# Kernel tuning notes

Hardware: AMD Instinct MI355X
Metric: run time of the kernel (lower is better)

Reference implementation:

```python
"""One inference step of a 1-layer hybrid streaming encoder (Griffin-style parallel branches).

Layer (per layer l < DEPTH):
  xn = RMSNorm(x)
  [x_rnn | x_pool | gate_logits] = xn @ w_in        (one combined input projection)
  branch A: causal depthwise conv (width 4) -> RG-LRU (block-diagonal gates, per-token scan)
  branch B: multi-scale causal trailing-mean pooling (windows 2,4,8,16 on 4 channel groups),
            minus the token, per-group linear map, per-channel scale
  merged = sigmoid(g_A) * (A @ w_br_lru) + sigmoid(g_B) * (B @ w_br_pool)
  x = x + merged @ w_out
  x = x + ConvFFN(RMSNorm(x))    (up-projection -> causal depthwise conv width 3 -> GeGLU -> down)
final RMSNorm.

Inputs:
  x_prompt (BATCH, SEQ, D_MODEL)           first SEQ frames of new streams (positions 0..SEQ-1)
  x_sample (DEC_BATCH, DEC_SEQ, D_MODEL)   next frames of running streams (positions PAST_LEN..)
  state_lru_h    (DEPTH, DEC_BATCH, D_RNN)                 RG-LRU hidden state
  state_lru_conv (DEPTH, DEC_BATCH, LRU_CONV-1, D_RNN)     last 3 RG-LRU conv input rows
  state_pool     (DEPTH, DEC_BATCH, POOL_HIST, D_POOL)     last 15 pooling input rows
  state_ffn_conv (DEPTH, DEC_BATCH, FFN_CONV-1, 2*D_FF)    last 2 up-projected FFN rows
  followed by the weights (leading DEPTH axis per layer, norm_final shared).
Output tuple:
  (y_prompt (BATCH, SEQ, D_MODEL), y_sample (DEC_BATCH, DEC_SEQ, D_MODEL),
   new_lru_h_prompt (DEPTH, BATCH, D_RNN), new_lru_conv_prompt (DEPTH, BATCH, 3, D_RNN),
   new_pool_prompt (DEPTH, BATCH, 15, D_POOL), new_ffn_conv_prompt (DEPTH, BATCH, 2, 2*D_FF),
   new_lru_h_sample (DEPTH, DEC_BATCH, D_RNN), new_lru_conv_sample (DEPTH, DEC_BATCH, 3, D_RNN),
   new_pool_sample (DEPTH, DEC_BATCH, 15, D_POOL), new_ffn_conv_sample (DEPTH, DEC_BATCH, 2, 2*D_FF))
"""
import jax, jax.numpy as jnp
from jax import lax

D_MODEL = 1024
BATCH = 8
SEQ = 4096
DEPTH = 1
DEC_BATCH = 16
DEC_SEQ = 16
PAST_LEN = 2048

D_RNN = D_MODEL
N_LRU_BLOCKS = 16
LRU_BLOCK = D_RNN // N_LRU_BLOCKS
LRU_CONV = 4
LRU_C = 8.0
D_POOL = D_MODEL
POOL_WINDOWS = (2, 4, 8, 16)
N_POOL_GROUPS = len(POOL_WINDOWS)
POOL_GROUP = D_POOL // N_POOL_GROUPS
POOL_HIST = max(POOL_WINDOWS) - 1
N_BRANCH = 2
D_IN = D_RNN + D_POOL + N_BRANCH * D_MODEL
D_FF = 3 * D_MODEL
FFN_CONV = 3
EPS = 1e-6


def rmsnorm(x, g):
    xf = x.astype(jnp.float32)
    y = xf * lax.rsqrt(jnp.mean(xf * xf, axis=-1, keepdims=True) + EPS)
    return (y * g.astype(jnp.float32)).astype(x.dtype)


def causal_dwconv(x, prev, w, b):
    width = w.shape[0]
    t_len = x.shape[1]
    buf = jnp.concatenate([prev.astype(x.dtype), x], axis=1)
    y = buf[:, 0:t_len] * w[0]
    for k in range(1, width):
        y = y + buf[:, k:k + t_len] * w[k]
    return y + b, buf[:, -(width - 1):]


def rg_lru(u, h0, w_a, b_a, w_x, b_x, lam):
    bsz, t_len, _ = u.shape
    ub = u.reshape(bsz, t_len, N_LRU_BLOCKS, LRU_BLOCK)
    r = jax.nn.sigmoid(jnp.einsum('btnc,ncd->btnd', ub, w_a).reshape(bsz, t_len, D_RNN) + b_a)
    i = jax.nn.sigmoid(jnp.einsum('btnc,ncd->btnd', ub, w_x).reshape(bsz, t_len, D_RNN) + b_x)
    log_a = (-LRU_C * r.astype(jnp.float32)) * jax.nn.softplus(-lam.astype(jnp.float32))
    a = jnp.exp(log_a)
    mult = jnp.sqrt(-jnp.expm1(2.0 * log_a))
    b = mult * (i * u).astype(jnp.float32)
    b = b.at[:, 0].add(a[:, 0] * h0.astype(jnp.float32))

    def combine(left, right):
        a1, b1 = left
        a2, b2 = right
        return a1 * a2, a2 * b1 + b2

    _, h = lax.associative_scan(combine, (a, b), axis=1)
    return h.astype(u.dtype), h[:, -1]


def multiscale_pool(p, prev, offset, w_pool, scale):
    bsz, t_len, _ = p.shape
    buf = jnp.concatenate([prev.astype(p.dtype), p], axis=1)
    buf_f = buf.astype(jnp.float32)
    cs = jnp.concatenate([jnp.zeros((bsz, 1, D_POOL), jnp.float32), jnp.cumsum(buf_f, axis=1)], axis=1)
    end = cs[:, POOL_HIST + 1:]
    pos = offset + jnp.arange(t_len)
    outs = []
    for g, w in enumerate(POOL_WINDOWS):
        sl = slice(g * POOL_GROUP, (g + 1) * POOL_GROUP)
        start = POOL_HIST + 1 - w
        s = end[..., sl] - cs[:, start:start + t_len, sl]
        cnt = jnp.minimum(pos + 1, w).astype(jnp.float32)[None, :, None]
        outs.append(s / cnt)
    pooled = (jnp.concatenate(outs, axis=-1) - p.astype(jnp.float32)).astype(p.dtype)
    pooled = pooled.reshape(bsz, t_len, N_POOL_GROUPS, POOL_GROUP)
    y = jnp.einsum('btgc,gcd->btgd', pooled, w_pool).reshape(bsz, t_len, D_POOL) * scale
    return y, buf[:, -POOL_HIST:]


def conv_ffn(xn, prev, w_up, w_conv, b_conv, w_down):
    h = xn @ w_up
    h, new_buf = causal_dwconv(h, prev, w_conv, b_conv)
    g, v = h[..., :D_FF], h[..., D_FF:]
    return (jax.nn.gelu(g) * v) @ w_down, new_buf


def trunk_layer(x, h0, lru_buf, pool_buf, ffn_buf, offset,
                norm_mix, w_in, conv_lru_w, conv_lru_b, w_ra, b_ra, w_ix, b_ix, lru_lambda,
                w_pool, pool_scale, w_br_lru, w_br_pool, w_out,
                norm_ffn, w_up, conv_ffn_w, conv_ffn_b, w_down):
    bsz, t_len, _ = x.shape
    xn = rmsnorm(x, norm_mix)
    z = xn @ w_in
    x_rnn = z[..., :D_RNN]
    x_pool = z[..., D_RNN:D_RNN + D_POOL]
    gate_logits = z[..., D_RNN + D_POOL:].reshape(bsz, t_len, N_BRANCH, D_MODEL)
    u, new_lru_buf = causal_dwconv(x_rnn, lru_buf, conv_lru_w, conv_lru_b)
    h, h_last = rg_lru(u, h0, w_ra, b_ra, w_ix, b_ix, lru_lambda)
    pp, new_pool_buf = multiscale_pool(x_pool, pool_buf, offset, w_pool, pool_scale)
    gates = jax.nn.sigmoid(gate_logits)
    merged = gates[:, :, 0] * (h @ w_br_lru) + gates[:, :, 1] * (pp @ w_br_pool)
    x = x + merged @ w_out
    f, new_ffn_buf = conv_ffn(rmsnorm(x, norm_ffn), ffn_buf, w_up, conv_ffn_w, conv_ffn_b, w_down)
    x = x + f
    return x, h_last, new_lru_buf, new_pool_buf, new_ffn_buf


def run_stack(x, st_h, st_lru, st_pool, st_ffn, offset, layer_w, norm_final):
    hs, lrus, pools, ffns = [], [], [], []
    for l in range(DEPTH):
        x, h_last, lb, pb, fb = trunk_layer(x, st_h[l], st_lru[l], st_pool[l], st_ffn[l], offset,
                                           *[w[l] for w in layer_w])
        hs.append(h_last)
        lrus.append(lb)
        pools.append(pb)
        ffns.append(fb)
    return (rmsnorm(x, norm_final), jnp.stack(hs), jnp.stack(lrus), jnp.stack(pools), jnp.stack(ffns))


def setup_inputs(seed: int = 0) -> dict:
    key = jax.random.key(seed)
    ks = jax.random.split(key, 32)

    def nrm(k, shape, scale):
        return jax.random.normal(k, shape, jnp.float32) * scale

    u_lam = jax.random.uniform(ks[12], (DEPTH, D_RNN), jnp.float32, 0.9, 0.999)
    return {
        'x_prompt': nrm(ks[0], (BATCH, SEQ, D_MODEL), 1.0),
        'x_sample': nrm(ks[1], (DEC_BATCH, DEC_SEQ, D_MODEL), 1.0),
        'state_lru_h': nrm(ks[2], (DEPTH, DEC_BATCH, D_RNN), 0.5),
        'state_lru_conv': nrm(ks[3], (DEPTH, DEC_BATCH, LRU_CONV - 1, D_RNN), 1.0),
        'state_pool': nrm(ks[4], (DEPTH, DEC_BATCH, POOL_HIST, D_POOL), 1.0),
        'state_ffn_conv': nrm(ks[5], (DEPTH, DEC_BATCH, FFN_CONV - 1, 2 * D_FF), 1.0),
        'norm_mix': 1.0 + nrm(ks[6], (DEPTH, D_MODEL), 0.02),
        'w_in': nrm(ks[7], (DEPTH, D_MODEL, D_IN), D_MODEL ** -0.5),
        'conv_lru_w': nrm(ks[8], (DEPTH, LRU_CONV, D_RNN), 0.5),
        'conv_lru_b': nrm(ks[9], (DEPTH, D_RNN), 0.02),
        'w_ra': nrm(ks[10], (DEPTH, N_LRU_BLOCKS, LRU_BLOCK, LRU_BLOCK), LRU_BLOCK ** -0.5),
        'b_ra': nrm(ks[11], (DEPTH, D_RNN), 0.02),
        'w_ix': nrm(ks[13], (DEPTH, N_LRU_BLOCKS, LRU_BLOCK, LRU_BLOCK), LRU_BLOCK ** -0.5),
        'b_ix': nrm(ks[14], (DEPTH, D_RNN), 0.02),
        'lru_lambda': jnp.log(u_lam) - jnp.log1p(-u_lam),
        'w_pool': nrm(ks[15], (DEPTH, N_POOL_GROUPS, POOL_GROUP, POOL_GROUP), POOL_GROUP ** -0.5),
        'pool_scale': 1.0 + nrm(ks[16], (DEPTH, D_POOL), 0.02),
        'w_br_lru': nrm(ks[17], (DEPTH, D_RNN, D_MODEL), D_RNN ** -0.5),
        'w_br_pool': nrm(ks[18], (DEPTH, D_POOL, D_MODEL), D_POOL ** -0.5),
        'w_out': nrm(ks[19], (DEPTH, D_MODEL, D_MODEL), D_MODEL ** -0.5),
        'norm_ffn': 1.0 + nrm(ks[20], (DEPTH, D_MODEL), 0.02),
        'w_up': nrm(ks[21], (DEPTH, D_MODEL, 2 * D_FF), D_MODEL ** -0.5),
        'conv_ffn_w': nrm(ks[22], (DEPTH, FFN_CONV, 2 * D_FF), 0.5),
        'conv_ffn_b': nrm(ks[23], (DEPTH, 2 * D_FF), 0.02),
        'w_down': nrm(ks[24], (DEPTH, D_FF, D_MODEL), D_FF ** -0.5),
        'norm_final': 1.0 + nrm(ks[25], (D_MODEL,), 0.02),
    }


def reference(x_prompt, x_sample, state_lru_h, state_lru_conv, state_pool, state_ffn_conv,
              norm_mix, w_in, conv_lru_w, conv_lru_b, w_ra, b_ra, w_ix, b_ix, lru_lambda,
              w_pool, pool_scale, w_br_lru, w_br_pool, w_out,
              norm_ffn, w_up, conv_ffn_w, conv_ffn_b, w_down, norm_final):
    layer_w = (norm_mix, w_in, conv_lru_w, conv_lru_b, w_ra, b_ra, w_ix, b_ix, lru_lambda,
               w_pool, pool_scale, w_br_lru, w_br_pool, w_out,
               norm_ffn, w_up, conv_ffn_w, conv_ffn_b, w_down)
    dt = x_prompt.dtype
    p_h0 = jnp.zeros((DEPTH, BATCH, D_RNN), jnp.float32)
    p_lru0 = jnp.zeros((DEPTH, BATCH, LRU_CONV - 1, D_RNN), dt)
    p_pool0 = jnp.zeros((DEPTH, BATCH, POOL_HIST, D_POOL), dt)
    p_ffn0 = jnp.zeros((DEPTH, BATCH, FFN_CONV - 1, 2 * D_FF), dt)
    y_prompt, p_h, p_lru, p_pool, p_ffn = run_stack(x_prompt, p_h0, p_lru0, p_pool0, p_ffn0, 0,
                                                    layer_w, norm_final)
    y_sample, s_h, s_lru, s_pool, s_ffn = run_stack(x_sample, state_lru_h, state_lru_conv, state_pool,
                                                    state_ffn_conv, PAST_LEN, layer_w, norm_final)
    return (y_prompt, y_sample, p_h, p_lru, p_pool, p_ffn, s_h, s_lru, s_pool, s_ffn)
```

## Files before the change

kernel.hip:

```cpp
#include <hip/hip_runtime.h>
#include <cstdio>
#include <cstdint>
#define MK_ONE_LAUNCH 1
namespace pg8 {
#define PG8_LAS __attribute__((address_space(3)))
typedef unsigned short bf16_t;
typedef short bf16x8 __attribute__((ext_vector_type(8)));
typedef float f32x4 __attribute__((ext_vector_type(4)));
typedef unsigned u32x4 __attribute__((ext_vector_type(4)));
typedef unsigned u32x2 __attribute__((ext_vector_type(2)));
constexpr int BM = 256, BK = 64, HALF = 128, HTB = HALF * BK * 2  , STAGE_BYTES = 8 * HTB, NXCD = 8, WGM = 8;

__host__ __device__ __forceinline__ int lds_byte(int r, int c) { const int st = (r >> 4) * 2 + (c >> 5), rr = r & 15, cc = c & 31, ob = rr * 64 + cc * 2; return st * 1024 + (ob ^ (((ob >> 9) & 1) << 5)); }
__host__ __device__ __forceinline__ void stage_rc(int b, int& R, int& C) { const int st = b / 1024, sb = b % 1024, swz = sb ^ (((sb >> 9) & 1) << 5); R = (st >> 1) * 16 + swz / 64; C = (st & 1) * 32 + (swz % 64) / 2; }
__host__ __device__ __forceinline__ int perm32(int rho) { const int n = rho >> 4, i = rho & 15; return 8 * (i >> 2) + 4 * n + (i & 3); }
__host__ __device__ __forceinline__ int amap_row(int R) { return 128 * (R >> 6) + 8 * (R & 15) + ((R >> 4) & 3); }

struct Unit { int pm, pn; };
struct Gemm { const bf16_t* A; const bf16_t* Bt; int K, lda, ldb; };

struct StaticOrder {
    int nM, nN, nwg, G, c;
    __host__ __device__ void init(int M, int N, int G_, int c_) { nM = M / BM; nN = N / BM; nwg = nM * nN; G = G_; c = c_; }
    __host__ __device__ bool next(int i, Unit& u) const {
// ... 334 lines not shown
    const bf16* G; bf16* MG;
    template <int NA, int NB> __device__ __forceinline__ void mid(f32x4 (&acc)[NA][NB][4][2], const Unit& u, int rowoff, int coloff, int wr, int wc, int fr, int fq) const {
        int pm_ = u.pm, pn_ = u.pn; asm volatile("" : "+s"(pm_), "+s"(pn_));
        const int row0 = pm_ * 256 + rowoff + wr * 64 + fr, col0 = pn_ * 256 + coloff + wc * 32 + 8 * fq;
#pragma unroll
        for (int ai = 0; ai < NA; ++ai)
#pragma unroll
            for (int m = 0; m < 4; ++m) { const size_t row = (size_t)(row0 + ai * 128 + m * 16);
#pragma unroll
                for (int bj = 0; bj < NB; ++bj) { const int col = col0 + bj * 128;
                    const v4u ga = *(const v4u*)(G + row * 2048 + col), gb = *(const v4u*)(G + row * 2048 + 1024 + col);
                    const float a_[8] = {bflo(ga.x), bfhi(ga.x), bflo(ga.y), bfhi(ga.y), bflo(ga.z), bfhi(ga.z), bflo(ga.w), bfhi(ga.w)};
                    const float b_[8] = {bflo(gb.x), bfhi(gb.x), bflo(gb.y), bfhi(gb.y), bflo(gb.z), bfhi(gb.z), bflo(gb.w), bfhi(gb.w)};
#pragma unroll
                    for (int e = 0; e < 4; ++e) { acc[ai][bj][m][0][e] *= a_[e] * __builtin_amdgcn_rcpf(fmaxf(b_[e], 1e-30f)); acc[ai][bj][m][1][e] *= a_[4 + e] * __builtin_amdgcn_rcpf(fmaxf(b_[4 + e], 1e-30f)); } } }
    }
    template <int NA, int NB> __device__ __forceinline__ void run(f32x4 (&acc)[NA][NB][4][2], const Unit& u, int rowoff, int coloff, int wr, int wc, int fr, int fq) const {
        const int row0 = u.pm * 256 + rowoff + wr * 64 + fr, col0 = u.pn * 256 + coloff + wc * 32 + 8 * fq;
#pragma unroll
        for (int ai = 0; ai < NA; ++ai)
#pragma unroll
            for (int m = 0; m < 4; ++m) { const size_t row = (size_t)(row0 + ai * 128 + m * 16);
#pragma unroll
                for (int bj = 0; bj < NB; ++bj) { const int col = col0 + bj * 128;
                    const v4u gw = *(const v4u*)(G + row * 2048 + 1024 + col);
                    const f32x4 g0 = {bflo(gw.x), bfhi(gw.x), bflo(gw.y), bfhi(gw.y)}, g1 = {bflo(gw.z), bfhi(gw.z), bflo(gw.w), bfhi(gw.w)};
                    const f32x4 v0 = acc[ai][bj][m][0] * g0, v1 = acc[ai][bj][m][1] * g1;
                    v4u w; w.x = pg8::cvt_pk_bf16(v0[0], v0[1]); w.y = pg8::cvt_pk_bf16(v0[2], v0[3]); w.z = pg8::cvt_pk_bf16(v1[0], v1[1]); w.w = pg8::cvt_pk_bf16(v1[2], v1[3]);
                    *(v4u*)(MG + row * 1024 + col) = w; } }
    }
};
template <bool DOWN> struct EpiRes {
    static constexpr bool PERM = true, AMAP = false, MID = false;
    const float* xp; const float* xs; float* Y; bf16* XG2; const float* g2; float* SSQ;
    template <int NA, int NB> __device__ __forceinline__ void run(f32x4 (&acc)[NA][NB][4][2], const Unit& u, int rowoff, int coloff, int wr, int wc, int fr, int fq) const {
        const int row0 = u.pm * 256 + rowoff + wr * 64 + fr, col0 = u.pn * 256 + coloff + wc * 32 + 8 * fq;
        const float* xb = DOWN ? (const float*)Y : (u.pm < STILE ? xp : xs - (size_t)MP * DM);
        f32x4 gg[NB][2];
        if (!DOWN) {
#pragma unroll
            for (int bj = 0; bj < NB; ++bj) { gg[bj][0] = *(const f32x4*)(g2 + col0 + bj * 128); gg[bj][1] = *(const f32x4*)(g2 + col0 + bj * 128 + 4); } }
#pragma unroll
        for (int ai = 0; ai < NA; ++ai)
#pragma unroll
            for (int m = 0; m < 4; ++m) { const size_t row = (size_t)(row0 + ai * 128 + m * 16);
#pragma unroll
                for (int bj = 0; bj < NB; ++bj) { const size_t off = row * 1024 + col0 + bj * 128;
                    f32x4 v0 = acc[ai][bj][m][0] + *(const f32x4*)(xb + off), v1 = acc[ai][bj][m][1] + *(const f32x4*)(xb + off + 4);
                    *(f32x4*)(Y + off) = v0; *(f32x4*)(Y + off + 4) = v1;
                    float s = (v0[0] * v0[0] + v0[1] * v0[1]) + (v0[2] * v0[2] + v0[3] * v0[3]) + (v1[0] * v1[0] + v1[1] * v1[1]) + (v1[2] * v1[2] + v1[3] * v1[3]);
                    if (!DOWN) { v0 *= gg[bj][0]; v1 *= gg[bj][1];
                        v4u w; w.x = pg8::cvt_pk_bf16(v0[0], v0[1]); w.y = pg8::cvt_pk_bf16(v0[2], v0[3]); w.z = pg8::cvt_pk_bf16(v1[0], v1[1]); w.w = pg8::cvt_pk_bf16(v1[2], v1[3]);
                        *(v4u*)(XG2 + off) = w; }
                    s += __shfl_xor(s, 16); s += __shfl_xor(s, 32);
                    if (fq == 0) SSQ[row * 32 + u.pn * 8 + ((coloff >> 7) + bj) * 4 + wc] = s; } }
    }
};
__device__ __forceinline__ float row_rs(const float* SSQ, size_t row) {
    const f32x4* q = (const f32x4*)(SSQ + row * 32); float s = 0.f;
#pragma unroll
    for (int k = 0; k < 8; ++k) { const f32x4 a = q[k]; s += (a[0] + a[1]) + (a[2] + a[3]); }
    return 1.0f / sqrtf(s * (1.f / DM) + EPS);
}
struct EpiFinal {
    static constexpr bool PERM = true, AMAP = false, MID = false;
    float* Y; const float* gf; float* XS; unsigned* cnt; unsigned* tmo;
    template <int NA, int NB> __device__ __forceinline__ void run(f32x4 (&acc)[NA][NB][4][2], const Unit& u, int rowoff, int coloff, int wr, int wc, int fr, int fq) const {
        const int row0 = u.pm * 256 + rowoff + wr * 64 + fr, col0 = u.pn * 256 + coloff + wc * 32 + 8 * fq;
#pragma unroll
        for (int ai = 0; ai < NA; ++ai)
#pragma unroll
            for (int m = 0; m < 4; ++m) { const size_t row = (size_t)(row0 + ai * 128 + m * 16);
#pragma unroll
                for (int bj = 0; bj < NB; ++bj) { const size_t off = row * 1024 + col0 + bj * 128;
                    acc[ai][bj][m][0] += *(const f32x4*)(Y + off); acc[ai][bj][m][1] += *(const f32x4*)(Y + off + 4);
                    const f32x4 v0 = acc[ai][bj][m][0], v1 = acc[ai][bj][m][1];
                    float s = (v0[0] * v0[0] + v0[1] * v0[1]) + (v0[2] * v0[2] + v0[3] * v0[3]) + (v1[0] * v1[0] + v1[1] * v1[1]) + (v1[2] * v1[2] + v1[3] * v1[3]);
                    s += __shfl_xor(s, 16); s += __shfl_xor(s, 32);
                    if (fq == 0) __hip_atomic_store(XS + row * 32 + u.pn * 8 + ((coloff >> 7) + bj) * 4 + wc, s, __ATOMIC_RELAXED, __HIP_MEMORY_SCOPE_AGENT); } }
        asm volatile("s_waitcnt vmcnt(0)" ::: "memory");
        unsigned* c = cnt + 32 * ((NA == 2) ? u.pm : (STILE + (rowoff >> 7)));
        const unsigned want = (NA == 2) ? 32u : 64u;
        if ((threadIdx.x & 63) == 0) __hip_atomic_fetch_add(c, 1u, __ATOMIC_RELAXED, __HIP_MEMORY_SCOPE_AGENT);
        { unsigned sp = 0;
          while ((unsigned)__builtin_amdgcn_readfirstlane(__hip_atomic_load(c, __ATOMIC_RELAXED, __HIP_MEMORY_SCOPE_AGENT)) < want) {
              __builtin_amdgcn_s_sleep(2);
              if ((++sp & 255u) == 0u) { if (__builtin_amdgcn_readfirstlane(__hip_atomic_load(tmo, __ATOMIC_RELAXED, __HIP_MEMORY_SCOPE_AGENT)) != 0u) break; if (sp > (1u << 20)) { if ((threadIdx.x & 63) == 0) atomicAdd(tmo, 1u); break; } } } }
        f32x4 gg[NB][2];
#pragma unroll
        for (int bj = 0; bj < NB; ++bj) { gg[bj][0] = *(const f32x4*)(gf + col0 + bj * 128); gg[bj][1] = *(const f32x4*)(gf + col0 + bj * 128 + 4); }
#pragma unroll
        for (int ai = 0; ai < NA; ++ai)
#pragma unroll
            for (int m = 0; m < 4; ++m) { const size_t row = (size_t)(row0 + ai * 128 + m * 16); float t = 0.f;
#pragma unroll
                for (int k = 0; k < 8; ++k) t += __hip_atomic_load(XS + row * 32 + fq * 8 + k, __ATOMIC_RELAXED, __HIP_MEMORY_SCOPE_AGENT);
                t += __shfl_xor(t, 16); t += __shfl_xor(t, 32);
                const float rs = 1.0f / sqrtf(t * (1.f / DM) + EPS);
#pragma unroll
                for (int bj = 0; bj < NB; ++bj) { const size_t off = row * 1024 + col0 + bj * 128;
                    *(f32x4*)(Y + off) = acc[ai][bj][m][0] * rs * gg[bj][0]; *(f32x4*)(Y + off + 4) = acc[ai][bj][m][1] * rs * gg[bj][1]; } }
    }
};
struct EpiW {
    static constexpr bool PERM = true, AMAP = false, MID = false;
    bf16* O;
    template <int NA, int NB> __device__ __forceinline__ void run(f32x4 (&acc)[NA][NB][4][2], const Unit& u, int rowoff, int coloff, int wr, int wc, int fr, int fq) const {
        const int row0 = u.pm * 256 + rowoff + wr * 64 + fr, col0 = u.pn * 256 + coloff + wc * 32 + 8 * fq;
#pragma unroll
        for (int ai = 0; ai < NA; ++ai)
#pragma unroll
            for (int m = 0; m < 4; ++m)
#pragma unroll
                for (int bj = 0; bj < NB; ++bj) { const f32x4 v0 = acc[ai][bj][m][0], v1 = acc[ai][bj][m][1];
                    v4u w; w.x = pg8::cvt_pk_bf16(v0[0], v0[1]); w.y = pg8::cvt_pk_bf16(v0[2], v0[3]); w.z = pg8::cvt_pk_bf16(v1[0], v1[1]); w.w = pg8::cvt_pk_bf16(v1[2], v1[3]);
                    *(v4u*)(O + (size_t)(row0 + ai * 128 + m * 16) * 2048 + col0 + bj * 128) = w; }
    }
};
struct EpiUpS {
    static constexpr bool PERM = true, AMAP = false, MID = false;
    bf16* ACT; const float* cw; const float* cb; const float* stf; float* ofs; const float* SSQ;
    template <int NA, int NB> __device__ __forceinline__ void run(f32x4 (&acc)[NA][NB][4][2], const Unit& u, int rowoff, int coloff, int wr, int wc, int fr, int fq) const {
        static_assert(NA == 1 && NB == 2, "sample FFN epilogue works on half sub-units");
        int pn_ = u.pn, ro_ = rowoff, fr_ = fr, fq_ = fq, wr_ = wr, wc_ = wc; asm volatile("" : "+s"(pn_), "+s"(ro_), "+v"(fr_), "+v"(fq_), "+s"(wr_), "+s"(wc_));
        const int cbase = 32 * wc_ + 8 * fq_, gcol = 128 * pn_ + cbase;
#pragma unroll
        for (int m = 0; m < 4; ++m) {
            asm volatile("" ::: "memory");
            const int lrow = ro_ + wr_ * 64 + m * 16 + fr_, seq = lrow >> 4; const size_t row = (size_t)MP + lrow;
            const float rs = row_rs(SSQ, row);
            unsigned pk[4];
// ... 104 lines not shown
    {
        bf16* XN = (bf16*)(ws + WS_R0); const float* g1 = p.in[I_NMIX];
        f32x4 gv[4];
#pragma unroll
        for (int j = 0; j < 4; ++j) gv[j] = *((const f32x4*)g1 + lane + 64 * j);
        for (int m0 = gw; m0 < M; m0 += 2 * NGW) {
            f32x4 v[2][4]; float s[2];
#pragma unroll
            for (int r = 0; r < 2; ++r) { const int m = m0 + r * NGW; s[r] = 0.f;
                if (m < M) { const float* xrow = m < MP ? p.in[I_XP] + (size_t)m * DM : p.in[I_XS] + (size_t)(m - MP) * DM; const f32x4* xr = (const f32x4*)xrow + lane;
#pragma unroll
                    for (int j = 0; j < 4; ++j) v[r][j] = xr[64 * j]; } }
#pragma unroll
            for (int r = 0; r < 2; ++r) { const int m = m0 + r * NGW;
                if (m < M) {
#pragma unroll
                    for (int j = 0; j < 4; ++j) s[r] += (v[r][j][0] * v[r][j][0] + v[r][j][1] * v[r][j][1]) + (v[r][j][2] * v[r][j][2] + v[r][j][3] * v[r][j][3]);
                    const float rstd = 1.0f / sqrtf(wave_sum(s[r]) * (1.f / DM) + EPS);
                    v2u* o8 = (v2u*)(XN + (size_t)m * DM) + lane;
#pragma unroll
                    for (int j = 0; j < 4; ++j) { const f32x4 y = v[r][j] * rstd * gv[j]; v2u o; o.x = pk2(y[0], y[1]); o.y = pk2(y[2], y[3]); o8[64 * j] = o; } } }
        }
    }
}
__device__ __forceinline__ void p1_weights(const KP& p, LAS unsigned char* lds, int gw, int NGW, int wave, int lane) {
    LAS float* scr = (LAS float*)(lds + wave * 16384);
    unsigned char* ws = p.ws;
    bf16* Wcat_t = (bf16*)(ws + WS_WCAT); bf16* Wout_t = (bf16*)(ws + WS_WOUT); bf16* Wup_t = (bf16*)(ws + WS_WUP); bf16* Wdn_t = (bf16*)(ws + WS_WDN);
    constexpr int I_UP = (DM / 64) * (DUP / 32), I_SQ = (DM / 64) * (DM / 32), I_DN = (DFF / 64) * (DM / 32);
    for (int it = gw; it < I_UP + 2 * I_SQ + I_DN; it += NGW) {
        int r = it;
        if (r < I_SQ) { const int nblk = DM / 32; p0_transpose_item(p.in[I_WBRL], DM, 64 * (r / nblk), 32 * (r % nblk), Wcat_t, 2048, 0, RowId(), nullptr, scr, lane); continue; } r -= I_SQ;
        if (r < I_SQ) { const int nblk = DM / 32; p0_transpose_item(p.in[I_WOUT], DM, 64 * (r / nblk), 32 * (r % nblk), Wout_t, DM, 0, RowId(), nullptr, scr, lane); continue; } r -= I_SQ;
        if (r < I_UP) { const int nblk = DUP / 32; p0_transpose_item(p.in[I_WUP], DUP, 64 * (r / nblk), 32 * (r % nblk), Wup_t, DM, 0, RowUp(), nullptr, scr, lane); continue; } r -= I_UP;
        { const int nblk = DM / 32; p0_transpose_item(p.in[I_WDN], DM, 64 * (r / nblk), 32 * (r % nblk), Wdn_t, DFF, 0, RowId(), nullptr, scr, lane); }
    }
}

constexpr int XR_OFF = 0, XR_BYTES = 16 * 19 * 128, SEG_OFF = 40960, CIN_OFF = 45056;
template <bool FINAL>
__device__ __forceinline__ void lru_unit(const KP& p, LAS unsigned char* lds, int pm, int n, int tid, int lane, int wave) {
    constexpr bool samp = true;
    const bf16* ZR = (const bf16*)(p.ws + WS_R1); const bf16* Wg_t = (const bf16*)(p.ws + WS_WG);
    typedef float f32x2v __attribute__((ext_vector_type(2)));
    f32x2v* SUMM = (f32x2v*)(p.ws + WS_SUMM);
    bf16* HP = (bf16*)(p.ws + WS_R3);
    LAS unsigned char* XR = lds + XR_OFF; LAS f32x2v* SEG = (LAS f32x2v*)(lds + SEG_OFF); LAS float* CIN = (LAS float*)(lds + CIN_OFF);
    const int t0 = samp ? 0 : 256 * (pm & 15);
    __syncthreads();
    for (int idx = tid; idx < 304 * 8; idx += NWAVES * 64) {
        const int row = idx >> 3, ck = idx & 7, g = row / 19, k = row - g * 19, tt = 16 * g + k - 3;
        v4u v = {0u, 0u, 0u, 0u};
        if (!samp) { if (t0 + tt >= 0) v = *(const v4u*)(ZR + (size_t)(pm * 256 + tt) * 2048 + n * 64 + ck * 8); }
        else if (k < 3) { const float* s = p.in[I_STLC] + (size_t)(g * 3 + k) * DM + n * 64 + ck * 8; const f32x4 a = *(const f32x4*)s, b = *(const f32x4*)(s + 4);
            v.x = pk2(a[0], a[1]); v.y = pk2(a[2], a[3]); v.z = pk2(b[0], b[1]); v.w = pk2(b[2], b[3]); }
        else v = *(const v4u*)(ZR + (size_t)(MP + 16 * g + k - 3) * 2048 + n * 64 + ck * 8);
        *(LAS v4u*)(XR + row * 128 + ck * 16) = v;
    }
    if (FINAL && !samp && tid < 64) {
        const int npre = pm & 15; f32x2v sv[15];
#pragma unroll
        for (int k = 0; k < 15; ++k) sv[k] = (k < npre) ? SUMM[(size_t)(pm - npre + k) * DM + n * 64 + tid] : (f32x2v){1.f, 0.f};
        float c = 0.f;
#pragma unroll
        for (int k = 0; k < 15; ++k) c = sv[k].y + sv[k].x * c;
        CIN[tid] = c;
    }
// ... 257 lines not shown
        for (int c = 0; c < 32; ++c) { const int tc = 32 * wave + c; const bf16* wr_ = Wup_t + (size_t)(256 * pn + tc) * DM + 16 * lane;
            const v4u w0 = *(const v4u*)wr_, w1 = *(const v4u*)(wr_ + 8);
            const float wv[16] = {bflo(w0.x), bfhi(w0.x), bflo(w0.y), bfhi(w0.y), bflo(w0.z), bfhi(w0.z), bflo(w0.w), bfhi(w0.w), bflo(w1.x), bfhi(w1.x), bflo(w1.y), bfhi(w1.y), bflo(w1.z), bfhi(w1.z), bflo(w1.w), bfhi(w1.w)};
            float p0 = 0.f, p1 = 0.f;
#pragma unroll
            for (int e = 0; e < 16; ++e) { p0 += xa[0][e] * wv[e]; p1 += xa[1][e] * wv[e]; }
            p0 = wave_sum(p0); p1 = wave_sum(p1);
            if (lane == 0) { ES[tc] = p0 * rsh[0]; ES[256 + tc] = p1 * rsh[1]; } }
    } else { ES[tid] = 0.f; }
    __syncthreads();
}

__device__ __forceinline__ void final_norm(const KP& p, int gw, int NGW, int lane) {
    const float* SSQ2 = (const float*)(p.ws + WS_SSQ2); const float* gf = p.in[I_NFIN];
    f32x4 gv[4];
#pragma unroll
    for (int j = 0; j < 4; ++j) gv[j] = *((const f32x4*)gf + lane + 64 * j);
    for (int m = gw; m < M; m += NGW) {
        const float sv = (lane < 32) ? SSQ2[(size_t)m * 32 + lane] : 0.f;
        const float rstd = 1.0f / sqrtf(wave_sum(sv) * (1.f / DM) + EPS);
        f32x4* yr = (f32x4*)(p.out + OFF_Y + (size_t)m * DM) + lane;
#pragma unroll
        for (int j = 0; j < 4; ++j) { const f32x4 v = yr[64 * j]; yr[64 * j] = v * rstd * gv[j]; }
    }
}
#ifndef MK_ONE_LAUNCH
#define MK_ONE_LAUNCH 1
#endif
#ifndef PG8_SP2
#define PG8_SP2 true
#endif
#ifndef PG8_ALIGN
#define PG8_ALIGN true
#endif
constexpr int N_PHASES = 10;
__global__ void __launch_bounds__(NWAVES * 64, 2) mk_fwd(KP p) {
    extern __shared__ __attribute__((aligned(16))) unsigned char lds_raw[];
    LAS unsigned char* lds = (LAS unsigned char*)lds_raw;
    const int tid = threadIdx.x, lane = tid & 63, wave = __builtin_amdgcn_readfirstlane(tid >> 6);
    const int G = gridDim.x, bx = blockIdx.x, vcu = (G % 8 == 0) ? (bx % 8) * (G / 8) + bx / 8 : bx;
    volatile LAS unsigned* MISC = (volatile LAS unsigned*)(lds + MISC_OFF);
    if (tid < 32) MISC[tid] = 0u;
    __syncthreads();
    unsigned* ctl = (unsigned*)(p.ws + WS_CTL);
    const int lo = p.ph_lo, hi = p.ph_hi;
    XcdBarrier bar; bar.bar = ctl + CW_BAR; bar.x = 0; bar.st = MISC + 8;
    if (hi - lo > 1) bar = xcd_barrier_post(ctl + CW_BAR, MISC + 8);
#ifndef PH_MASK
#define PH_MASK 0x3ff
#endif
#define IN(k) (((PH_MASK >> (k)) & 1) && lo <= (k) && (k) < hi)
#ifndef REP_MASK
#define REP_MASK 0
#endif
#define PH(k) if (IN(k)) for (int rep_ = 0; rep_ <= ((REP_MASK >> (k)) & 1); ++rep_)
#define REPBAR() do { if (rep_) xcd_barrier(bar); } while (0)
#define SEAM(k) do { if (IN(k) && IN((k) + 1)) xcd_barrier(bar); } while (0)
    unsigned char* ws = p.ws;
    bf16* XN = (bf16*)(ws + WS_R0); bf16* MG = (bf16*)(ws + WS_R0); bf16* ZR = (bf16*)(ws + WS_R1); bf16* XG2 = (bf16*)(ws + WS_R1);
    bf16* GT = (bf16*)(ws + WS_R2); bf16* HP = (bf16*)(ws + WS_R3); bf16* ACT = (bf16*)(ws + WS_R2);
    bf16* Win_t = (bf16*)(ws + WS_WIN); bf16* Wcat_t = (bf16*)(ws + WS_WCAT); bf16* Wout_t = (bf16*)(ws + WS_WOUT); bf16* Wup_t = (bf16*)(ws + WS_WUP); bf16* Wdn_t = (bf16*)(ws + WS_WDN);
    float* SSQ = (float*)(ws + WS_SSQ); float* SSQ2 = (float*)(ws + WS_SSQ2);
    float* Y = p.out + OFF_Y;

    PH(0) { REPBAR(); p0_prologue(p, lds, vcu, G, wave, lane); }
    SEAM(0);
    PH(1) { REPBAR();
        pg8::Gemm g{XN, Win_t, DM, DM, DM}; pg8::StaticOrder S; S.init(MP, DIN, G, bx);
        EpiZ E{ZR, GT};
        pg8::gemm_phase<EpiZ, pg8::StaticOrder, PG8_ALIGN, PG8_SP2>(lds, g, S, E);
        for (int su = bx; su < 64; su += G) pg8::sub_gemm<1>(lds, g, STILE, su >> 2, (su >> 1) & 1, su & 1, E);
        if (G > 64) { if (bx >= 64) p1_weights(p, lds, (bx - 64) * NWAVES + wave, (G - 64) * NWAVES, wave, lane); } else p1_weights(p, lds, bx * NWAVES + wave, G * NWAVES, wave, lane);
    }
    SEAM(1);
    PH(2) { REPBAR();
        state_copy(p, bx * NWAVES * 64 + tid, G * NWAVES * 64);
        for (int su = bx; su < 64; su += G) {
            const int g_ = su >> 4, q = su & 15; pg8::Gemm gw_{(const bf16*)(ws + WS_WBP) + 256 * g_, (const bf16*)(ws + WS_WPOOL) + (size_t)g_ * 65536, 256, DM, 256};
            EpiW EW{Wcat_t + 1024 + 256 * g_}; pg8::sub_gemm<1>(lds, gw_, q >> 2, 0, (q >> 1) & 1, q & 1, EW); }
        for (int t = bx; t < NBATCH * 32; t += G) lru_task(p, lds, t >> 5, (t >> 1) & 15, t & 1, tid, lane, wave);
        for (int L = bx; L < 16 + NTILE * 4; L += G) {
            if (L < 16) lru_unit<true>(p, lds, STILE, L, tid, lane, wave);
            else { const int r = L - 16; pool_unit(p, r >> 2, r & 3, tid); }
        }
    }
    if (IN(2) && IN(4)) xcd_barrier(bar);
    PH(4) { REPBAR();
        pg8::Gemm g{HP, Wcat_t, 2048, 2048, 2048}; pg8::StaticOrder S; S.init(MP, DM, G, bx);
        EpiBr E{GT, MG};
        pg8::gemm_phase<EpiBr, pg8::StaticOrder, PG8_ALIGN, PG8_SP2>(lds, g, S, E);
        for (int su = bx; su < 16; su += G) pg8::sub_gemm<1>(lds, g, STILE, su >> 2, (su >> 1) & 1, su & 1, E);
    }
    if (IN(4) && IN(6)) xcd_barrier(bar);
    PH(6) { REPBAR();
        pg8::Gemm g{MG, Wout_t, DM, DM, DM}; pg8::StaticOrder S; S.init(MP, DM, G, bx);
        EpiRes<false> E{p.in[I_XP], p.in[I_XS], Y, XG2, p.in[I_NFFN], SSQ};
        pg8::gemm_phase<EpiRes<false>, pg8::StaticOrder, PG8_ALIGN, PG8_SP2>(lds, g, S, E);
        for (int su = bx; su < 16; su += G) pg8::sub_gemm<1>(lds, g, STILE, su >> 2, (su >> 1) & 1, su & 1, E);
    }
    SEAM(6);
    PH(7) { REPBAR();
        pg8::Gemm g{XG2, Wup_t, DM, DM, DM};
        for (int sidx = vcu; sidx < 768; sidx += G) {
            const int rg = sidx >> 8, v = sidx & 255, x = v >> 5, w = v & 31, pm0 = 4 * (4 * x + (w >> 3)), pn = 8 * rg + (w & 7);
            strip_pre(p, lds, pm0, pn, 4, tid, lane, wave);
            pg8::StripOrder S{pm0, pn, 4};
            EpiUp E{ACT, p.in[I_CFW], p.in[I_CFB], p.in[I_STFFN], p.out + OFF_FCP, p.out + OFF_FCS, lds, pm0};
            pg8::gemm_phase<EpiUp, pg8::StripOrder, false, PG8_SP2>(lds, g, S, E);
        }
        { EpiUpS ES{ACT, p.in[I_CFW], p.in[I_CFB], p.in[I_STFFN], p.out + OFF_FCS, SSQ};
          for (int su = bx; su < 48; su += G) pg8::sub_gemm<2>(lds, g, STILE, su >> 1, su & 1, 0, ES); }
    }
    SEAM(7);
    const bool fuse_final = (G == 256);
    PH(8) { REPBAR();
        pg8::Gemm g{ACT, Wdn_t, DFF, DFF, DFF}; pg8::StaticOrder S; S.init(MP, DM, G, bx);
        if (fuse_final) {
            EpiFinal E{Y, p.in[I_NFIN], SSQ2, ctl + CW_PANEL, ctl + CW_BAR + XB_TMO};
            pg8::gemm_phase<EpiFinal, pg8::StaticOrder, true  , PG8_SP2>(lds, g, S, E);
            for (int su = bx; su < 16; su += G) pg8::sub_gemm<1>(lds, g, STILE, su >> 2, (su >> 1) & 1, su & 1, E);
        } else {
            EpiRes<true> E{nullptr, nullptr, Y, nullptr, nullptr, SSQ2};
            pg8::gemm_phase<EpiRes<true>, pg8::StaticOrder, PG8_ALIGN, PG8_SP2>(lds, g, S, E);
            for (int su = bx; su < 16; su += G) pg8::sub_gemm<1>(lds, g, STILE, su >> 2, (su >> 1) & 1, su & 1, E);
        }
    }
    if (!fuse_final) { SEAM(8);
        PH(9) { REPBAR(); final_norm(p, vcu * NWAVES + wave, G * NWAVES, lane); } }
#undef IN
#undef SEAM
}

extern "C" void kernel_launch(void* const* d_in, const int* in_sizes, int n_in, void* d_out, int out_size, void* d_ws, size_t ws_size, hipStream_t stream) {
    static int grid = 0;
    if (grid == 0) {
        if (n_in != 26 || in_sizes[0] != MP * DM || (size_t)out_size != OUT_TOTAL || ws_size < WS_END) {
            fprintf(stderr, "kernel_launch: unexpected shapes: n_in %d in0 %d out %d ws %zu (need %zu)\n", n_in, n_in > 0 ? in_sizes[0] : -1, out_size, ws_size, (size_t)WS_END); grid = -1; return; }
        int dev = 0, cus = 0, per_cu = 0;
        if (hipGetDevice(&dev) != hipSuccess || hipDeviceGetAttribute(&cus, hipDeviceAttributeMultiprocessorCount, dev) != hipSuccess) { fprintf(stderr, "kernel_launch: device query failed\n"); grid = -1; return; }
        if (hipFuncSetAttribute((const void*)mk_fwd, hipFuncAttributeMaxDynamicSharedMemorySize, LDS_BYTES) != hipSuccess) { fprintf(stderr, "kernel_launch: hipFuncSetAttribute failed\n"); grid = -1; return; }
        if (hipOccupancyMaxActiveBlocksPerMultiprocessor(&per_cu, (const void*)mk_fwd, NWAVES * 64, LDS_BYTES) != hipSuccess || per_cu < 1) {
            fprintf(stderr, "kernel_launch: occupancy query reports %d blocks per CU\n", per_cu); (void)hipGetLastError(); per_cu = 1; }
        grid = cus;
        fprintf(stderr, "kernel_launch: grid %d (cus %d, occupancy %d/CU)\n", grid, cus, per_cu);
    }
    if (grid < 0) return;
    if (hipMemsetAsync((char*)d_ws + WS_CTL, 0, CTL_ZERO_BYTES, stream) != hipSuccess) { fprintf(stderr, "kernel_launch: memset failed\n"); return; }
    KP a{};
    for (int i = 0; i < 26; ++i) a.in[i] = (const float*)d_in[i];
    a.out = (float*)d_out; a.ws = (unsigned char*)d_ws;
#if MK_ONE_LAUNCH
    a.ph_lo = 0; a.ph_hi = N_PHASES;
    hipLaunchKernelGGL(mk_fwd, dim3(grid), dim3(NWAVES * 64), LDS_BYTES, stream, a);
#else
    for (int k = 0; k < N_PHASES; ++k) { a.ph_lo = k; a.ph_hi = k + 1; hipLaunchKernelGGL(mk_fwd, dim3(grid), dim3(NWAVES * 64), LDS_BYTES, stream, a); }
#endif
    const hipError_t le = hipPeekAtLastError();
    if (le != hipSuccess) fprintf(stderr, "kernel_launch: launch failed: %s\n", hipGetErrorName(le));
}
```

Measured before the change: 1.509 ms.

## Store residual x1 as bf16, fold FFN norm gain into W_up, reorganize final-norm reduction

The attention-output residual epilogue now writes only a bf16 copy of x1 instead of an fp32 Y plus a gain-scaled bf16 copy. The FFN RMSNorm gain is folded into the transposed up-projection weights. The down-projection epilogues re-read x1 from the bf16 buffer, which cuts fp32 traffic but costs residual precision. The fused final-norm epilogue first reduces row sums of squares in LDS, then publishes fewer global partials and has only one wave spin on the panel counter. Small-tile sub-GEMMs are also moved ahead of the main tiles in two phases, and the multi-launch path gains a phase-timing probe.

```diff
diff --git a/kernel.hip b/kernel.hip
--- a/kernel.hip
+++ b/kernel.hip
@@ -390,26 +390,22 @@
 };
 template <bool DOWN> struct EpiRes {
     static constexpr bool PERM = true, AMAP = false, MID = false;
-    const float* xp; const float* xs; float* Y; bf16* XG2; const float* g2; float* SSQ;
+    const float* xp; const float* xs; float* Y; bf16* X1B; float* SSQ;
     template <int NA, int NB> __device__ __forceinline__ void run(f32x4 (&acc)[NA][NB][4][2], const Unit& u, int rowoff, int coloff, int wr, int wc, int fr, int fq) const {
         const int row0 = u.pm * 256 + rowoff + wr * 64 + fr, col0 = u.pn * 256 + coloff + wc * 32 + 8 * fq;
-        const float* xb = DOWN ? (const float*)Y : (u.pm < STILE ? xp : xs - (size_t)MP * DM);
-        f32x4 gg[NB][2];
-        if (!DOWN) {
-#pragma unroll
-            for (int bj = 0; bj < NB; ++bj) { gg[bj][0] = *(const f32x4*)(g2 + col0 + bj * 128); gg[bj][1] = *(const f32x4*)(g2 + col0 + bj * 128 + 4); } }
+        const float* xb = (u.pm < STILE ? xp : xs - (size_t)MP * DM);
 #pragma unroll
         for (int ai = 0; ai < NA; ++ai)
 #pragma unroll
             for (int m = 0; m < 4; ++m) { const size_t row = (size_t)(row0 + ai * 128 + m * 16);
 #pragma unroll
-                for (int bj = 0; bj < NB; ++bj) { const size_t off = row * 1024 + col0 + bj * 128;
-                    f32x4 v0 = acc[ai][bj][m][0] + *(const f32x4*)(xb + off), v1 = acc[ai][bj][m][1] + *(const f32x4*)(xb + off + 4);
-                    *(f32x4*)(Y + off) = v0; *(f32x4*)(Y + off + 4) = v1;
+                for (int bj = 0; bj < NB; ++bj) { const size_t off = row * 1024 + col0 + bj * 128; f32x4 v0, v1;
+                    if (!DOWN) { v0 = acc[ai][bj][m][0] + *(const f32x4*)(xb + off); v1 = acc[ai][bj][m][1] + *(const f32x4*)(xb + off + 4); }
+                    else { const v4u w = *(const v4u*)(X1B + off); v0 = acc[ai][bj][m][0] + (f32x4){bflo(w.x), bfhi(w.x), bflo(w.y), bfhi(w.y)}; v1 = acc[ai][bj][m][1] + (f32x4){bflo(w.z), bfhi(w.z), bflo(w.w), bfhi(w.w)}; }
                     float s = (v0[0] * v0[0] + v0[1] * v0[1]) + (v0[2] * v0[2] + v0[3] * v0[3]) + (v1[0] * v1[0] + v1[1] * v1[1]) + (v1[2] * v1[2] + v1[3] * v1[3]);
-                    if (!DOWN) { v0 *= gg[bj][0]; v1 *= gg[bj][1];
-                        v4u w; w.x = pg8::cvt_pk_bf16(v0[0], v0[1]); w.y = pg8::cvt_pk_bf16(v0[2], v0[3]); w.z = pg8::cvt_pk_bf16(v1[0], v1[1]); w.w = pg8::cvt_pk_bf16(v1[2], v1[3]);
-                        *(v4u*)(XG2 + off) = w; }
+                    if (!DOWN) { v4u w; w.x = pg8::cvt_pk_bf16(v0[0], v0[1]); w.y = pg8::cvt_pk_bf16(v0[2], v0[3]); w.z = pg8::cvt_pk_bf16(v1[0], v1[1]); w.w = pg8::cvt_pk_bf16(v1[2], v1[3]);
+                        *(v4u*)(X1B + off) = w; }
+                    else { *(f32x4*)(Y + off) = v0; *(f32x4*)(Y + off + 4) = v1; }
                     s += __shfl_xor(s, 16); s += __shfl_xor(s, 32);
                     if (fq == 0) SSQ[row * 32 + u.pn * 8 + ((coloff >> 7) + bj) * 4 + wc] = s; } }
     }
@@ -422,39 +418,51 @@
 }
 struct EpiFinal {
     static constexpr bool PERM = true, AMAP = false, MID = false;
-    float* Y; const float* gf; float* XS; unsigned* cnt; unsigned* tmo;
+    float* Y; const bf16* X1B; const float* gf; float* XS; unsigned* cnt; unsigned* tmo; LAS unsigned char* lx;
     template <int NA, int NB> __device__ __forceinline__ void run(f32x4 (&acc)[NA][NB][4][2], const Unit& u, int rowoff, int coloff, int wr, int wc, int fr, int fq) const {
-        const int row0 = u.pm * 256 + rowoff + wr * 64 + fr, col0 = u.pn * 256 + coloff + wc * 32 + 8 * fq;
+        LAS float* P = (LAS float*)(lx + RS_OFF); LAS float* S = P + 2048;
+        int tid = threadIdx.x, pm_ = u.pm, pn_ = u.pn, fr_ = fr, fq_ = fq, wr_ = wr, wc_ = wc;
+        asm volatile("" : "+v"(tid), "+s"(pm_), "+s"(pn_), "+v"(fr_), "+v"(fq_), "+s"(wr_), "+s"(wc_));
+        const int wid = tid >> 6, lane = tid & 63;
+        const int lrow0 = rowoff + wr_ * 64 + fr_, col0 = pn_ * 256 + coloff + wc_ * 32 + 8 * fq_, bj0 = coloff >> 7;
 #pragma unroll
         for (int ai = 0; ai < NA; ++ai)
 #pragma unroll
-            for (int m = 0; m < 4; ++m) { const size_t row = (size_t)(row0 + ai * 128 + m * 16);
+            for (int m = 0; m < 4; ++m) { const int lrow = lrow0 + ai * 128 + m * 16; const size_t row = (size_t)pm_ * 256 + lrow;
 #pragma unroll
                 for (int bj = 0; bj < NB; ++bj) { const size_t off = row * 1024 + col0 + bj * 128;
-                    acc[ai][bj][m][0] += *(const f32x4*)(Y + off); acc[ai][bj][m][1] += *(const f32x4*)(Y + off + 4);
+                    { const v4u w = *(const v4u*)(X1B + off); acc[ai][bj][m][0] += (f32x4){bflo(w.x), bfhi(w.x), bflo(w.y), bfhi(w.y)}; acc[ai][bj][m][1] += (f32x4){bflo(w.z), bfhi(w.z), bflo(w.w), bfhi(w.w)}; }
                     const f32x4 v0 = acc[ai][bj][m][0], v1 = acc[ai][bj][m][1];
                     float s = (v0[0] * v0[0] + v0[1] * v0[1]) + (v0[2] * v0[2] + v0[3] * v0[3]) + (v1[0] * v1[0] + v1[1] * v1[1]) + (v1[2] * v1[2] + v1[3] * v1[3]);
                     s += __shfl_xor(s, 16); s += __shfl_xor(s, 32);
-                    if (fq == 0) __hip_atomic_store(XS + row * 32 + u.pn * 8 + ((coloff >> 7) + bj) * 4 + wc, s, __ATOMIC_RELAXED, __HIP_MEMORY_SCOPE_AGENT); } }
+                    if (fq_ == 0) P[lrow * 8 + (bj0 + bj) * 4 + wc_] = s; } }
+        asm volatile("s_waitcnt lgkmcnt(0)" ::: "memory"); __builtin_amdgcn_s_barrier(); asm volatile("" ::: "memory");
+        constexpr int RPW = (NA == 2) ? 32 : 16;
+        const int nslot = (NA == 2) ? 4 : 8, slot = (NA == 2) ? pn_ : 2 * pn_ + bj0;
+        const int prow = rowoff + wid * RPW + (lane & (RPW - 1));
+        float* xs = XS + (size_t)pm_ * 2048;
+        if (lane < RPW) { const LAS float* pp = P + prow * 8 + (NA == 2 ? 0 : bj0 * 4); float t = (pp[0] + pp[1]) + (pp[2] + pp[3]); if (NA == 2) t += (pp[4] + pp[5]) + (pp[6] + pp[7]);
+            __hip_atomic_store(xs + slot * 256 + prow, t, __ATOMIC_RELAXED, __HIP_MEMORY_SCOPE_AGENT); }
         asm volatile("s_waitcnt vmcnt(0)" ::: "memory");
-        unsigned* c = cnt + 32 * ((NA == 2) ? u.pm : (STILE + (rowoff >> 7)));
-        const unsigned want = (NA == 2) ? 32u : 64u;
-        if ((threadIdx.x & 63) == 0) __hip_atomic_fetch_add(c, 1u, __ATOMIC_RELAXED, __HIP_MEMORY_SCOPE_AGENT);
-        { unsigned sp = 0;
-          while ((unsigned)__builtin_amdgcn_readfirstlane(__hip_atomic_load(c, __ATOMIC_RELAXED, __HIP_MEMORY_SCOPE_AGENT)) < want) {
-              __builtin_amdgcn_s_sleep(2);
-              if ((++sp & 255u) == 0u) { if (__builtin_amdgcn_readfirstlane(__hip_atomic_load(tmo, __ATOMIC_RELAXED, __HIP_MEMORY_SCOPE_AGENT)) != 0u) break; if (sp > (1u << 20)) { if ((threadIdx.x & 63) == 0) atomicAdd(tmo, 1u); break; } } } }
+        unsigned* c = cnt + 32 * ((NA == 2) ? pm_ : (STILE + (rowoff >> 7)));
+        if (lane == 0) __hip_atomic_fetch_add(c, 1u, __ATOMIC_RELAXED, __HIP_MEMORY_SCOPE_AGENT);
+        if (wid == 0) { const unsigned want = 8u * (unsigned)nslot; unsigned sp = 0;
+            while ((unsigned)__builtin_amdgcn_readfirstlane(__hip_atomic_load(c, __ATOMIC_RELAXED, __HIP_MEMORY_SCOPE_AGENT)) < want) {
+                __builtin_amdgcn_s_sleep(1);
+                if ((++sp & 255u) == 0u) { if (__builtin_amdgcn_readfirstlane(__hip_atomic_load(tmo, __ATOMIC_RELAXED, __HIP_MEMORY_SCOPE_AGENT)) != 0u) break; if (sp > (1u << 20)) { if (lane == 0) atomicAdd(tmo, 1u); break; } } } }
+        asm volatile("s_waitcnt vmcnt(0) lgkmcnt(0)" ::: "memory"); __builtin_amdgcn_s_barrier(); asm volatile("" ::: "memory");
+        if (lane < RPW) { float t = 0.f;
+#pragma unroll
+            for (int k = 0; k < 8; ++k) if (k < nslot) t += __hip_atomic_load(xs + k * 256 + prow, __ATOMIC_RELAXED, __HIP_MEMORY_SCOPE_AGENT);
+            S[prow] = 1.0f / sqrtf(t * (1.f / DM) + EPS); }
+        asm volatile("s_waitcnt lgkmcnt(0)" ::: "memory"); __builtin_amdgcn_s_barrier(); asm volatile("" ::: "memory");
         f32x4 gg[NB][2];
 #pragma unroll
         for (int bj = 0; bj < NB; ++bj) { gg[bj][0] = *(const f32x4*)(gf + col0 + bj * 128); gg[bj][1] = *(const f32x4*)(gf + col0 + bj * 128 + 4); }
 #pragma unroll
         for (int ai = 0; ai < NA; ++ai)
 #pragma unroll
-            for (int m = 0; m < 4; ++m) { const size_t row = (size_t)(row0 + ai * 128 + m * 16); float t = 0.f;
-#pragma unroll
-                for (int k = 0; k < 8; ++k) t += __hip_atomic_load(XS + row * 32 + fq * 8 + k, __ATOMIC_RELAXED, __HIP_MEMORY_SCOPE_AGENT);
-                t += __shfl_xor(t, 16); t += __shfl_xor(t, 32);
-                const float rs = 1.0f / sqrtf(t * (1.f / DM) + EPS);
+            for (int m = 0; m < 4; ++m) { const int lrow = lrow0 + ai * 128 + m * 16; const size_t row = (size_t)pm_ * 256 + lrow; const float rs = S[lrow];
 #pragma unroll
                 for (int bj = 0; bj < NB; ++bj) { const size_t off = row * 1024 + col0 + bj * 128;
                     *(f32x4*)(Y + off) = acc[ai][bj][m][0] * rs * gg[bj][0]; *(f32x4*)(Y + off + 4) = acc[ai][bj][m][1] * rs * gg[bj][1]; } }
@@ -625,7 +633,7 @@
         int r = it;
         if (r < I_SQ) { const int nblk = DM / 32; p0_transpose_item(p.in[I_WBRL], DM, 64 * (r / nblk), 32 * (r % nblk), Wcat_t, 2048, 0, RowId(), nullptr, scr, lane); continue; } r -= I_SQ;
         if (r < I_SQ) { const int nblk = DM / 32; p0_transpose_item(p.in[I_WOUT], DM, 64 * (r / nblk), 32 * (r % nblk), Wout_t, DM, 0, RowId(), nullptr, scr, lane); continue; } r -= I_SQ;
-        if (r < I_UP) { const int nblk = DUP / 32; p0_transpose_item(p.in[I_WUP], DUP, 64 * (r / nblk), 32 * (r % nblk), Wup_t, DM, 0, RowUp(), nullptr, scr, lane); continue; } r -= I_UP;
+        if (r < I_UP) { const int nblk = DUP / 32; p0_transpose_item(p.in[I_WUP], DUP, 64 * (r / nblk), 32 * (r % nblk), Wup_t, DM, 0, RowUp(), p.in[I_NFFN]  , scr, lane); continue; } r -= I_UP;
         { const int nblk = DM / 32; p0_transpose_item(p.in[I_WDN], DM, 64 * (r / nblk), 32 * (r % nblk), Wdn_t, DFF, 0, RowId(), nullptr, scr, lane); }
     }
 }
@@ -949,6 +957,9 @@
 #endif
 #ifndef PG8_ALIGN
 #define PG8_ALIGN true
+#endif
+#ifndef FUSE_FINAL
+#define FUSE_FINAL 1
 #endif
 constexpr int N_PHASES = 10;
 __global__ void __launch_bounds__(NWAVES * 64, 2) mk_fwd(KP p) {
@@ -985,8 +996,8 @@
     PH(1) { REPBAR();
         pg8::Gemm g{XN, Win_t, DM, DM, DM}; pg8::StaticOrder S; S.init(MP, DIN, G, bx);
         EpiZ E{ZR, GT};
+        for (int su = bx; su < 64; su += G) pg8::sub_gemm<1>(lds, g, STILE, su >> 2, (su >> 1) & 1, su & 1, E);
         pg8::gemm_phase<EpiZ, pg8::StaticOrder, PG8_ALIGN, PG8_SP2>(lds, g, S, E);
-        for (int su = bx; su < 64; su += G) pg8::sub_gemm<1>(lds, g, STILE, su >> 2, (su >> 1) & 1, su & 1, E);
         if (G > 64) { if (bx >= 64) p1_weights(p, lds, (bx - 64) * NWAVES + wave, (G - 64) * NWAVES, wave, lane); } else p1_weights(p, lds, bx * NWAVES + wave, G * NWAVES, wave, lane);
     }
     SEAM(1);
@@ -1011,13 +1022,15 @@
     if (IN(4) && IN(6)) xcd_barrier(bar);
     PH(6) { REPBAR();
         pg8::Gemm g{MG, Wout_t, DM, DM, DM}; pg8::StaticOrder S; S.init(MP, DM, G, bx);
-        EpiRes<false> E{p.in[I_XP], p.in[I_XS], Y, XG2, p.in[I_NFFN], SSQ};
+        EpiRes<false> E{p.in[I_XP], p.in[I_XS], Y, XG2, SSQ};
         pg8::gemm_phase<EpiRes<false>, pg8::StaticOrder, PG8_ALIGN, PG8_SP2>(lds, g, S, E);
         for (int su = bx; su < 16; su += G) pg8::sub_gemm<1>(lds, g, STILE, su >> 2, (su >> 1) & 1, su & 1, E);
     }
     SEAM(6);
     PH(7) { REPBAR();
         pg8::Gemm g{XG2, Wup_t, DM, DM, DM};
+        { EpiUpS ES{ACT, p.in[I_CFW], p.in[I_CFB], p.in[I_STFFN], p.out + OFF_FCS, SSQ};
+          for (int su = bx; su < 48; su += G) pg8::sub_gemm<2>(lds, g, STILE, su >> 1, su & 1, 0, ES); }
         for (int sidx = vcu; sidx < 768; sidx += G) {
             const int rg = sidx >> 8, v = sidx & 255, x = v >> 5, w = v & 31, pm0 = 4 * (4 * x + (w >> 3)), pn = 8 * rg + (w & 7);
             strip_pre(p, lds, pm0, pn, 4, tid, lane, wave);
@@ -1025,19 +1038,17 @@
             EpiUp E{ACT, p.in[I_CFW], p.in[I_CFB], p.in[I_STFFN], p.out + OFF_FCP, p.out + OFF_FCS, lds, pm0};
             pg8::gemm_phase<EpiUp, pg8::StripOrder, false, PG8_SP2>(lds, g, S, E);
         }
-        { EpiUpS ES{ACT, p.in[I_CFW], p.in[I_CFB], p.in[I_STFFN], p.out + OFF_FCS, SSQ};
-          for (int su = bx; su < 48; su += G) pg8::sub_gemm<2>(lds, g, STILE, su >> 1, su & 1, 0, ES); }
     }
     SEAM(7);
-    const bool fuse_final = (G == 256);
+    const bool fuse_final = (G == 256) && FUSE_FINAL;
     PH(8) { REPBAR();
         pg8::Gemm g{ACT, Wdn_t, DFF, DFF, DFF}; pg8::StaticOrder S; S.init(MP, DM, G, bx);
         if (fuse_final) {
-            EpiFinal E{Y, p.in[I_NFIN], SSQ2, ctl + CW_PANEL, ctl + CW_BAR + XB_TMO};
+            EpiFinal E{Y, XG2, p.in[I_NFIN], SSQ2, ctl + CW_PANEL, ctl + CW_BAR + XB_TMO, lds};
             pg8::gemm_phase<EpiFinal, pg8::StaticOrder, true  , PG8_SP2>(lds, g, S, E);
             for (int su = bx; su < 16; su += G) pg8::sub_gemm<1>(lds, g, STILE, su >> 2, (su >> 1) & 1, su & 1, E);
         } else {
-            EpiRes<true> E{nullptr, nullptr, Y, nullptr, nullptr, SSQ2};
+            EpiRes<true> E{nullptr, nullptr, Y, XG2, SSQ2};
             pg8::gemm_phase<EpiRes<true>, pg8::StaticOrder, PG8_ALIGN, PG8_SP2>(lds, g, S, E);
             for (int su = bx; su < 16; su += G) pg8::sub_gemm<1>(lds, g, STILE, su >> 2, (su >> 1) & 1, su & 1, E);
         }
@@ -1070,7 +1081,12 @@
     a.ph_lo = 0; a.ph_hi = N_PHASES;
     hipLaunchKernelGGL(mk_fwd, dim3(grid), dim3(NWAVES * 64), LDS_BYTES, stream, a);
 #else
-    for (int k = 0; k < N_PHASES; ++k) { a.ph_lo = k; a.ph_hi = k + 1; hipLaunchKernelGGL(mk_fwd, dim3(grid), dim3(NWAVES * 64), LDS_BYTES, stream, a); }
+#ifndef PROBE_PHASE
+#define PROBE_PHASE -1
+#endif
+    { const int phs[7] = {0, 1, 2, 4, 6, 7, 8};
+      for (int i = 0; i < 7; ++i) { const int k = phs[i]; a.ph_lo = k; a.ph_hi = k + 1;
+          for (int rep = 0; rep < (k == PROBE_PHASE ? 2 : 1); ++rep) hipLaunchKernelGGL(mk_fwd, dim3(grid), dim3(NWAVES * 64), LDS_BYTES, stream, a); } }
 #endif
     const hipError_t le = hipPeekAtLastError();
     if (le != hipSuccess) fprintf(stderr, "kernel_launch: launch failed: %s\n", hipGetErrorName(le));
```

Measured after the change: 1.456 ms. 3.5% less time.
